# Optimization experiments

Measured on AMD Instinct MI355X. Metric: run time of the kernel, lower is better.

Reference implementation:

```python
"""Hybrid streaming-encoder residual block: Conformer convolution module and HGRN2 gated
linear recurrence run as parallel token mixers on the same RMS-normalised input. They share
one combined input projection and are merged by per-channel sigmoid gates (Griffin-style),
followed by one output projection. A squared-ReLU MLP channel mixer and a final RMSNorm
complete the trunk.

Inputs:  x (BATCH, SEQ, D_MODEL) float32 plus learned parameters (see setup_inputs).
Output:  (BATCH, SEQ, D_MODEL).
Every mixer is causal per frame, which is stricter than chunk-causal with CHUNK = 64.
"""
import jax, jax.numpy as jnp
from jax import lax

D_MODEL = 1024
BATCH = 8
SEQ = 4096
DEPTH = 1

CHUNK = 64
CONV_WIDTH = D_MODEL // 2
CONV_KERNEL = 31
HG_WIDTH = D_MODEL // 2
HG_HEAD_DIM = 128
HG_HEADS = HG_WIDTH // HG_HEAD_DIM
D_FF = 4 * D_MODEL
N_BRANCHES = 2
NORM_EPS = 1e-6
LN_EPS = 1e-5
IN_COLS = 2 * CONV_WIDTH + 4 * HG_WIDTH + N_BRANCHES * D_MODEL


def rms_norm(x, w):
    xf = x.astype(jnp.float32)
    y = xf * lax.rsqrt(jnp.mean(xf * xf, axis=-1, keepdims=True) + NORM_EPS)
    return (y * w.astype(jnp.float32)).astype(x.dtype)


def layer_norm(x, w, b):
    xf = x.astype(jnp.float32)
    mu = jnp.mean(xf, axis=-1, keepdims=True)
    xc = xf - mu
    var = jnp.mean(xc * xc, axis=-1, keepdims=True)
    y = xc * lax.rsqrt(var + LN_EPS) * w.astype(jnp.float32) + b.astype(jnp.float32)
    return y.astype(x.dtype)


def split_points():
    sizes = [CONV_WIDTH, CONV_WIDTH, HG_WIDTH, HG_WIDTH, HG_WIDTH, HG_WIDTH, D_MODEL]
    pts, acc = [], 0
    for s in sizes:
        acc += s
        pts.append(acc)
    return pts


def conformer_conv(a, a_gate, dw_w, dw_b, ln_w, ln_b, w_pw, b_pw):
    """GLU -> causal depthwise conv (width 31) -> LayerNorm over channels -> swish -> pointwise."""
    u = a * jax.nn.sigmoid(a_gate)
    u = lax.conv_general_dilated(
        u, dw_w.astype(u.dtype), window_strides=(1,),
        padding=[(CONV_KERNEL - 1, 0)],
        dimension_numbers=("NWC", "WIO", "NWC"),
        feature_group_count=CONV_WIDTH) + dw_b
    u = jax.nn.silu(layer_norm(u, ln_w, ln_b))
    return u @ w_pw + b_pw


def hgrn2_step(state, inp):
    """One chunk of the HGRN2 recurrence S_t = diag(f_t) S_{t-1} + (1 - f_t) i_t^T, o_t = S_t^T q_t.
    state: (B, H, dk, dv); q, k, v, g: (B, H, C, d); g = log f (<= 0)."""
    q, k, v, g = inp
    b = jnp.cumsum(g, axis=2)
    o_inter = jnp.einsum("bhtk,bhkv->bhtv", q * jnp.exp(b), state)
    causal = jnp.tril(jnp.ones((CHUNK, CHUNK), dtype=bool))
    diff = b[:, :, :, None, :] - b[:, :, None, :, :]
    decay = jnp.exp(jnp.where(causal[None, None, :, :, None], diff, -jnp.inf))
    scores = jnp.einsum("bhtk,bhsk,bhtsk->bhts", q, k, decay)
    o = o_inter + jnp.einsum("bhts,bhsv->bhtv", scores, v)
    b_last = b[:, :, -1:, :]
    new_state = jnp.exp(b_last[:, :, 0, :])[..., None] * state + jnp.einsum(
        "bhsk,bhsv->bhkv", k * jnp.exp(b_last - b), v)
    return new_state, o


def hgrn2(q, f_logit, i, g_out, lb, norm_w, w_o):
    """HGRN2 with lower-bounded forget gate, chunkwise over CHUNK frames, head RMSNorm, swish out-gate."""
    B, S, _ = q.shape
    n_chunks = S // CHUNK
    f = lb + (1.0 - lb) * jax.nn.sigmoid(f_logit.astype(jnp.float32))
    log_f = jnp.log(f)
    k = 1.0 - f

    def to_chunks(t):
        return t.astype(jnp.float32).reshape(B, n_chunks, CHUNK, HG_HEADS, HG_HEAD_DIM).transpose(1, 0, 3, 2, 4)

    qs, ks, vs, gs = to_chunks(q), to_chunks(k), to_chunks(i), to_chunks(log_f)
    s0 = jnp.zeros((B, HG_HEADS, HG_HEAD_DIM, HG_HEAD_DIM), jnp.float32)
    _, o = lax.scan(hgrn2_step, s0, (qs, ks, vs, gs))
    o = o.transpose(1, 0, 3, 2, 4).reshape(B, S, HG_HEADS, HG_HEAD_DIM)
    o = o * lax.rsqrt(jnp.mean(o * o, axis=-1, keepdims=True) + NORM_EPS)
    o = o * norm_w.astype(jnp.float32).reshape(HG_HEADS, HG_HEAD_DIM)
    o = o.reshape(B, S, HG_WIDTH) * jax.nn.silu(g_out.astype(jnp.float32))
    return o.astype(q.dtype) @ w_o


def setup_inputs(seed: int = 0) -> dict:
    key = jax.random.key(seed)
    ks = jax.random.split(key, 17)

    def nrm(k, shape, scale):
        return jax.random.normal(k, shape, jnp.float32) * scale

    return {
        "x": nrm(ks[0], (BATCH, SEQ, D_MODEL), 1.0),
        "norm_mix_w": 1.0 + nrm(ks[1], (DEPTH, D_MODEL), 0.02),
        "w_in": nrm(ks[2], (DEPTH, D_MODEL, IN_COLS), D_MODEL ** -0.5),
        "dw_conv_w": nrm(ks[3], (DEPTH, CONV_KERNEL, 1, CONV_WIDTH), CONV_KERNEL ** -0.5),
        "dw_conv_b": nrm(ks[4], (DEPTH, CONV_WIDTH), 0.02),
        "conv_ln_w": 1.0 + nrm(ks[5], (DEPTH, CONV_WIDTH), 0.02),
        "conv_ln_b": nrm(ks[6], (DEPTH, CONV_WIDTH), 0.02),
        "w_conv_out": nrm(ks[7], (DEPTH, CONV_WIDTH, D_MODEL), CONV_WIDTH ** -0.5),
        "b_conv_out": nrm(ks[8], (DEPTH, D_MODEL), 0.02),
        "hgrn_lb": nrm(ks[9], (DEPTH + 1, HG_WIDTH), 0.1),
        "hgrn_norm_w": 1.0 + nrm(ks[10], (DEPTH, HG_WIDTH), 0.02),
        "w_hgrn_out": nrm(ks[11], (DEPTH, HG_WIDTH, D_MODEL), HG_WIDTH ** -0.5),
        "w_out": nrm(ks[12], (DEPTH, D_MODEL, D_MODEL), D_MODEL ** -0.5),
        "norm_mlp_w": 1.0 + nrm(ks[13], (DEPTH, D_MODEL), 0.02),
        "w_mlp_up": nrm(ks[14], (DEPTH, D_MODEL, D_FF), D_MODEL ** -0.5),
        "w_mlp_down": nrm(ks[15], (DEPTH, D_FF, D_MODEL), D_FF ** -0.5),
        "norm_final_w": 1.0 + nrm(ks[16], (D_MODEL,), 0.02),
    }


def reference(x, norm_mix_w, w_in, dw_conv_w, dw_conv_b, conv_ln_w, conv_ln_b,
              w_conv_out, b_conv_out, hgrn_lb, hgrn_norm_w, w_hgrn_out, w_out,
              norm_mlp_w, w_mlp_up, w_mlp_down, norm_final_w):
    lower_bounds = jnp.cumsum(jax.nn.softmax(hgrn_lb.astype(jnp.float32), axis=0), axis=0)
    pts = split_points()
    for l in range(DEPTH):
        h = rms_norm(x, norm_mix_w[l])
        proj = h @ w_in[l]
        a, a_gate, hq, hf, hi, hg, gate_a, gate_b = jnp.split(proj, pts, axis=-1)
        y_conv = conformer_conv(a, a_gate, dw_conv_w[l], dw_conv_b[l], conv_ln_w[l], conv_ln_b[l],
                                w_conv_out[l], b_conv_out[l])
        y_rec = hgrn2(hq, hf, hi, hg, lower_bounds[l], hgrn_norm_w[l], w_hgrn_out[l])
        y = jax.nn.sigmoid(gate_a) * y_conv + jax.nn.sigmoid(gate_b) * y_rec
        x = x + y @ w_out[l]
        h = rms_norm(x, norm_mlp_w[l])
        x = x + jnp.square(jax.nn.relu(h @ w_mlp_up[l])) @ w_mlp_down[l]
    return rms_norm(x, norm_final_w)
```

## Files before the change

### kernel.hip

```cpp
#include <hip/hip_runtime.h>
#include <hip/hip_cooperative_groups.h>
#include <cstdio>
#include <cstdint>
namespace cg = cooperative_groups;

#ifndef MK_N_LAUNCHES
#define MK_N_LAUNCHES 1
#endif

#define LAS __attribute__((address_space(3)))
typedef unsigned short bf16_t;
typedef short bf16x8 __attribute__((ext_vector_type(8)));
typedef float f32x4 __attribute__((ext_vector_type(4)));
typedef float f32x2 __attribute__((ext_vector_type(2)));
typedef unsigned u32x4 __attribute__((ext_vector_type(4)));
typedef unsigned u32x2 __attribute__((ext_vector_type(2)));
typedef __bf16 bf16x2v __attribute__((ext_vector_type(2)));

__device__ __forceinline__ unsigned pk_bf16(float lo, float hi) { f32x2 v = {lo, hi}; bf16x2v b = __builtin_convertvector(v, bf16x2v); return __builtin_bit_cast(unsigned, b); }
__device__ __forceinline__ float bf_lo(unsigned w) { return __uint_as_float(w << 16); }
__device__ __forceinline__ float bf_hi(unsigned w) { return __uint_as_float(w & 0xffff0000u); }
__device__ __forceinline__ float sigm(float x) { return __builtin_amdgcn_rcpf(1.0f + __expf(-x)); }
__device__ __forceinline__ float wave_sum(float v) {
#pragma unroll
// ... 71 lines not shown
        for (int t = 0; t < nt; t += 2) {
            const bool last = (t == nt - 2);
            const char* a1 = cA + (size_t)(t + 1) * kstep;
            const char* a2 = last ? nA : cA + (size_t)(t + 2) * kstep; const char* b2 = last ? nB : cB + (size_t)(t + 2) * kstep;
            const char* a3 = a2 + kstep; const char* b3 = b2 + kstep;
            PG8_LDB(B0, 0, 0); PG8_LDB(B1, 0, 1); PG8_SCHED; PG8_LDA(At, 0, 0); PG8_STAGE(PG8_SA(1, 1), a1 + hstep, voffA);
            PG8_WAIT_V(8); PG8_WAIT_L(0); PG8_BAR; PG8_MMA(0, 0, At, B0); PG8_MMA(0, 1, At, B1); PG8_BAR; PG8_SCHED;
            PG8_LDA(At, 0, 1); PG8_STAGE(PG8_SB(0, 0), b2, voffB); PG8_STAGE(PG8_SB(0, 1), b2 + hstep, voffB); PG8_STAGE(PG8_SA(0, 0), a2, voffA);
            PG8_WAIT_V(8); PG8_WAIT_L(0); PG8_BAR; PG8_MMA(1, 0, At, B0); PG8_MMA(1, 1, At, B1); PG8_BAR; PG8_SCHED;
            PG8_LDB(B0, 1, 0); PG8_LDB(B1, 1, 1); PG8_SCHED; PG8_LDA(At, 1, 0); PG8_STAGE(PG8_SA(0, 1), a2 + hstep, voffA);
            PG8_WAIT_V(8); PG8_WAIT_L(0); PG8_BAR; PG8_MMA(0, 0, At, B0); PG8_MMA(0, 1, At, B1); PG8_BAR; PG8_SCHED;
            PG8_LDA(At, 1, 1); PG8_STAGE(PG8_SB(1, 0), b3, voffB); PG8_STAGE(PG8_SB(1, 1), b3 + hstep, voffB); PG8_STAGE(PG8_SA(1, 0), a3, voffA);
            PG8_WAIT_V(8); PG8_WAIT_L(0); PG8_BAR; PG8_MMA(1, 0, At, B0); PG8_MMA(1, 1, At, B1); PG8_BAR; PG8_SCHED;
            if constexpr (Epi::MID > 0) { if (t + 2 == Epi::MID) { int fr_ = fr, fq_ = fq; asm volatile("" : "+v"(fr_), "+v"(fq_)); E.mid(acc, cur, wr, wc, fr_, fq_); } }
        }
        if constexpr (ALIGN_EPI) { if (wr == 0) PG8_BAR; }
        { int fr_ = fr, fq_ = fq; asm volatile("" : "+v"(fr_), "+v"(fq_)); E(acc, cur, wr, wc, fr_, fq_); }
        if (!has_next) break;
#pragma unroll
        for (int a = 0; a < 2; ++a)
#pragma unroll
            for (int b = 0; b < 2; ++b)
#pragma unroll
                for (int m = 0; m < 4; ++m)
#pragma unroll
                    for (int n = 0; n < 2; ++n) acc[a][b][m][n] = (f32x4){0.f, 0.f, 0.f, 0.f};
        cur = nxt; cA = nA; cB = nB; ++ui;
        if constexpr (ALIGN_EPI) { if (wr == 1) PG8_BAR; }
    }
    PG8_WAIT_V(0);
    if constexpr (!ALIGN_EPI) { if (wr == 0) PG8_BAR; }
    PG8_BAR;
#undef PG8_SA
#undef PG8_SB
#undef PG8_STAGE
#undef PG8_LDA
#undef PG8_LDB
#undef PG8_MMA
#undef PG8_WAIT_V
#undef PG8_WAIT_L
#undef PG8_BAR
#undef PG8_SCHED
}
}

constexpr int NWAVES = 8, NTHR = 512;
constexpr int BATCH = 8, SEQ = 4096, D = 1024, M = BATCH * SEQ;
constexpr int CW = 512, HW = 512, HD = 128, NH = 4, FF = 4096, CK = 31, CH = 64, NCH = SEQ / CH;
constexpr int INC = 5120;
constexpr int NUNIT = BATCH * NCH * NH;
constexpr float NORM_EPS = 1e-6f, LN_EPS = 1e-5f;
constexpr float SS_SCALE = 16777216.0f, SS_INV = 1.0f / (16777216.0f * 1024.0f);

constexpr size_t MiB = 1u << 20;
constexpr size_t WS_RSTD1 = 1 * MiB;
constexpr size_t WS_SS2 = 1 * MiB + 256 * 1024;
constexpr size_t WS_SS3 = 1 * MiB + 512 * 1024;
constexpr size_t WS_DCH = 2 * MiB;
constexpr size_t WS_WIN = 4 * MiB;
constexpr size_t WS_WCAT = 14 * MiB;
constexpr size_t WS_WOUT = 16 * MiB;
constexpr size_t WS_WUP = 18 * MiB;
constexpr size_t WS_WDN = 26 * MiB;
constexpr size_t WS_XB = 34 * MiB;
constexpr size_t WS_SCH = WS_XB, WS_X1B = WS_XB;
constexpr size_t WS_U = 98 * MiB;
constexpr size_t WS_Q = 130 * MiB, WS_G = 162 * MiB, WS_V = 194 * MiB, WS_SG = 226 * MiB;
constexpr size_t WS_RAT = 258 * MiB, WS_GB = 322 * MiB;
constexpr size_t WS_YA = 386 * MiB;
constexpr size_t WS_Y = 98 * MiB;
constexpr size_t WS_HID = 98 * MiB;
constexpr size_t WS_END = 450 * MiB;
static_assert(WS_HID + (size_t)M * FF * 2 <= WS_YA + (size_t)M * D * 2 && WS_YA + (size_t)M * D * 2 == WS_END, "ws map");

constexpr int LDS_BYTES = 147456;

using pg8::Unit; using pg8::BM; using pg8::HALF;

struct EpiProj {
    static constexpr bool PERM = true; static constexpr int MID = 0;
    const float* rstd; const float* lbp; bf16_t *U, *Q, *G, *V, *SG, *RAT, *GB;
    __device__ __forceinline__ void operator()(const f32x4 (&acc)[2][2][4][2], const Unit& u, int wr, int wc, int fr, int fq) const {
        const int row0 = u.pm * BM + wr * 64 + fr, cw = wc * 32 + 8 * fq, pn = u.pn;
        if (pn < 4) {
#pragma unroll
            for (int ai = 0; ai < 2; ++ai)
#pragma unroll
                for (int m = 0; m < 4; ++m) { const int row = row0 + ai * HALF + m * 16; const float rs = rstd[row];
                    const f32x4 a0 = acc[ai][0][m][0] * rs, g0 = acc[ai][1][m][0] * rs, a1 = acc[ai][0][m][1] * rs, g1 = acc[ai][1][m][1] * rs;
                    u32x4 w; w.x = pk_bf16(a0[0] * sigm(g0[0]), a0[1] * sigm(g0[1])); w.y = pk_bf16(a0[2] * sigm(g0[2]), a0[3] * sigm(g0[3]));
                    w.z = pk_bf16(a1[0] * sigm(g1[0]), a1[1] * sigm(g1[1])); w.w = pk_bf16(a1[2] * sigm(g1[2]), a1[3] * sigm(g1[3]));
                    *(u32x4*)(U + (size_t)row * CW + pn * 128 + cw) = w; }
        } else if (pn < 12) {
            const int mode = (pn - 4) >> 1, cb = ((pn - 4) & 1) * 256;
            bf16_t* dst = Q + (size_t)mode * ((size_t)M * HW);
            if (mode == 1) {
#pragma unroll
                for (int bj = 0; bj < 2; ++bj) { const int c = cb + bj * HALF + cw;
                    const f32x4 l0a = *(const f32x4*)(lbp + c), l0b = *(const f32x4*)(lbp + c + 4), l1a = *(const f32x4*)(lbp + HW + c), l1b = *(const f32x4*)(lbp + HW + c + 4);
                    f32x4 lba, lbb;
#pragma unroll
                    for (int j = 0; j < 4; ++j) { lba[j] = sigm(l0a[j] - l1a[j]); lbb[j] = sigm(l0b[j] - l1b[j]); }
#pragma unroll
                    for (int ai = 0; ai < 2; ++ai)
#pragma unroll
                        for (int m = 0; m < 4; ++m) { const int row = row0 + ai * HALF + m * 16; const float rs = rstd[row];
                            f32x4 z0 = acc[ai][bj][m][0] * rs, z1 = acc[ai][bj][m][1] * rs;
#pragma unroll
                            for (int j = 0; j < 4; ++j) { z0[j] = __logf(lba[j] + (1.0f - lba[j]) * sigm(z0[j])); z1[j] = __logf(lbb[j] + (1.0f - lbb[j]) * sigm(z1[j])); }
                            u32x4 w; w.x = pk_bf16(z0[0], z0[1]); w.y = pk_bf16(z0[2], z0[3]); w.z = pk_bf16(z1[0], z1[1]); w.w = pk_bf16(z1[2], z1[3]);
                            *(u32x4*)(dst + (size_t)row * HW + c) = w; } }
            } else {
#pragma unroll
                for (int ai = 0; ai < 2; ++ai)
#pragma unroll
                    for (int m = 0; m < 4; ++m) { const int row = row0 + ai * HALF + m * 16; const float rs = rstd[row];
#pragma unroll
                        for (int bj = 0; bj < 2; ++bj) { f32x4 z0 = acc[ai][bj][m][0] * rs, z1 = acc[ai][bj][m][1] * rs;
                            if (mode == 3) {
#pragma unroll
                                for (int j = 0; j < 4; ++j) { z0[j] = z0[j] * sigm(z0[j]); z1[j] = z1[j] * sigm(z1[j]); } }
                            u32x4 w; w.x = pk_bf16(z0[0], z0[1]); w.y = pk_bf16(z0[2], z0[3]); w.z = pk_bf16(z1[0], z1[1]); w.w = pk_bf16(z1[2], z1[3]);
                            *(u32x4*)(dst + (size_t)row * HW + cb + bj * HALF + cw) = w; } }
            }
        } else {
            const int cb = (pn - 12) * 128 + cw;
#pragma unroll
            for (int ai = 0; ai < 2; ++ai)
#pragma unroll
                for (int m = 0; m < 4; ++m) { const int row = row0 + ai * HALF + m * 16; const float rs = rstd[row]; f32x4 r0, r1, b0, b1;
#pragma unroll
                    for (int j = 0; j < 4; ++j) {
                        { const float za = fminf(fmaxf(acc[ai][0][m][0][j] * rs, -30.f), 30.f), zb = fminf(fmaxf(acc[ai][1][m][0][j] * rs, -30.f), 30.f);
                          const float ea = 1.0f + __expf(-za), eb = 1.0f + __expf(-zb); b0[j] = __builtin_amdgcn_rcpf(eb); r0[j] = eb * __builtin_amdgcn_rcpf(ea); }
                        { const float za = fminf(fmaxf(acc[ai][0][m][1][j] * rs, -30.f), 30.f), zb = fminf(fmaxf(acc[ai][1][m][1][j] * rs, -30.f), 30.f);
                          const float ea = 1.0f + __expf(-za), eb = 1.0f + __expf(-zb); b1[j] = __builtin_amdgcn_rcpf(eb); r1[j] = eb * __builtin_amdgcn_rcpf(ea); } }
                    u32x4 w; w.x = pk_bf16(r0[0], r0[1]); w.y = pk_bf16(r0[2], r0[3]); w.z = pk_bf16(r1[0], r1[1]); w.w = pk_bf16(r1[2], r1[3]);
                    *(u32x4*)(RAT + (size_t)row * D + cb) = w;
                    w.x = pk_bf16(b0[0], b0[1]); w.y = pk_bf16(b0[2], b0[3]); w.z = pk_bf16(b1[0], b1[1]); w.w = pk_bf16(b1[2], b1[3]);
                    *(u32x4*)(GB + (size_t)row * D + cb) = w; }
        }
    }
};

struct EpiY {
    static constexpr bool PERM = true; static constexpr int MID = 8;
    const bf16_t* RAT; const bf16_t* GB; const float* bias; bf16_t* Y;
    __device__ __forceinline__ void mid(f32x4 (&acc)[2][2][4][2], const Unit& u, int wr, int wc, int fr, int fq) const {
        const int row0 = u.pm * BM + wr * 64 + fr, col0 = u.pn * BM + wc * 32 + 8 * fq;
#pragma unroll
        for (int bj = 0; bj < 2; ++bj) { const f32x4 b0 = *(const f32x4*)(bias + col0 + bj * HALF), b1 = *(const f32x4*)(bias + col0 + bj * HALF + 4);
#pragma unroll
            for (int ai = 0; ai < 2; ++ai)
#pragma unroll
                for (int m = 0; m < 4; ++m) { const int row = row0 + ai * HALF + m * 16; const u32x4 w = *(const u32x4*)(RAT + (size_t)row * D + col0 + bj * HALF);
                    acc[ai][bj][m][0] = (acc[ai][bj][m][0] + b0) * (f32x4){bf_lo(w.x), bf_hi(w.x), bf_lo(w.y), bf_hi(w.y)};
                    acc[ai][bj][m][1] = (acc[ai][bj][m][1] + b1) * (f32x4){bf_lo(w.z), bf_hi(w.z), bf_lo(w.w), bf_hi(w.w)};
                    if (m & 1) asm volatile("" ::: "memory"); } }
    }
    __device__ __forceinline__ void operator()(const f32x4 (&acc)[2][2][4][2], const Unit& u, int wr, int wc, int fr, int fq) const {
        const int row0 = u.pm * BM + wr * 64 + fr, col0 = u.pn * BM + wc * 32 + 8 * fq;
#pragma unroll
        for (int ai = 0; ai < 2; ++ai)
#pragma unroll
            for (int m = 0; m < 4; ++m) { const int row = row0 + ai * HALF + m * 16;
#pragma unroll
                for (int bj = 0; bj < 2; ++bj) { const u32x4 w = *(const u32x4*)(GB + (size_t)row * D + col0 + bj * HALF);
                    const f32x4 v0 = acc[ai][bj][m][0] * (f32x4){bf_lo(w.x), bf_hi(w.x), bf_lo(w.y), bf_hi(w.y)};
                    const f32x4 v1 = acc[ai][bj][m][1] * (f32x4){bf_lo(w.z), bf_hi(w.z), bf_lo(w.w), bf_hi(w.w)};
                    u32x4 o; o.x = pk_bf16(v0[0], v0[1]); o.y = pk_bf16(v0[2], v0[3]); o.z = pk_bf16(v1[0], v1[1]); o.w = pk_bf16(v1[2], v1[3]);
                    *(u32x4*)(Y + (size_t)row * D + col0 + bj * HALF) = o; }
                asm volatile("" ::: "memory"); }
    }
};

template <bool WITH_BF> struct EpiRes {
    static constexpr bool PERM = false; static constexpr int MID = 0;
    const float* base; float* out; bf16_t* xb; unsigned long long* ss;
    __device__ __forceinline__ void operator()(const f32x4 (&acc)[2][2][4][2], const Unit& u, int wr, int wc, int fr, int fq) const {
        const int row0 = u.pm * BM + wr * 64 + fr, col0 = u.pn * BM + wc * 32 + 4 * fq;
#pragma unroll
        for (int ai = 0; ai < 2; ++ai)
#pragma unroll
            for (int m = 0; m < 4; ++m) { const int row = row0 + ai * HALF + m * 16; const size_t off = (size_t)row * D + col0; float s = 0.f;
#pragma unroll
                for (int bj = 0; bj < 2; ++bj)
#pragma unroll
                    for (int n = 0; n < 2; ++n) { const size_t o2 = off + bj * HALF + n * 16; const f32x4 o = *(const f32x4*)(base + o2) + acc[ai][bj][m][n];
                        *(f32x4*)(out + o2) = o; s += (o[0] * o[0] + o[1] * o[1]) + (o[2] * o[2] + o[3] * o[3]);
                        if (WITH_BF) { u32x2 w; w.x = pk_bf16(o[0], o[1]); w.y = pk_bf16(o[2], o[3]); *(u32x2*)(xb + o2) = w; } }
                s += __shfl_xor(s, 16); s += __shfl_xor(s, 32);
                if (fq == 0) atomicAdd(ss + row, (unsigned long long)(s * SS_SCALE)); }
    }
};

struct EpiUp {
    static constexpr bool PERM = true; static constexpr int MID = 0;
    const unsigned long long* ss; bf16_t* H;
    __device__ __forceinline__ void operator()(const f32x4 (&acc)[2][2][4][2], const Unit& u, int wr, int wc, int fr, int fq) const {
        const int row0 = u.pm * BM + wr * 64 + fr, col0 = u.pn * BM + wc * 32 + 8 * fq;
#pragma unroll
        for (int ai = 0; ai < 2; ++ai)
#pragma unroll
            for (int m = 0; m < 4; ++m) { const int row = row0 + ai * HALF + m * 16; const float rs = rsqrtf((float)ss[row] * SS_INV + NORM_EPS);
#pragma unroll
                for (int bj = 0; bj < 2; ++bj) { f32x4 v0 = acc[ai][bj][m][0] * rs, v1 = acc[ai][bj][m][1] * rs;
#pragma unroll
                    for (int j = 0; j < 4; ++j) { v0[j] = fmaxf(v0[j], 0.f); v1[j] = fmaxf(v1[j], 0.f); }
                    v0 = v0 * v0; v1 = v1 * v1;
                    u32x4 o; o.x = pk_bf16(v0[0], v0[1]); o.y = pk_bf16(v0[2], v0[3]); o.z = pk_bf16(v1[0], v1[1]); o.w = pk_bf16(v1[2], v1[3]);
                    *(u32x4*)(H + (size_t)row * FF + col0 + bj * HALF) = o; } }
    }
};

struct Args { const float* in[17]; float* out; unsigned char* ws; int ph_lo, ph_hi; };

__device__ __forceinline__ void p0_transpose_item(const float* W, int N, bf16_t* WT, int ldk, int k_off, int drow0, const float* scale, LAS float* scr, int k0, int n0, int lane) {
#pragma unroll 8
    for (int i = 0; i < 32; ++i) { const int kk = 2 * i + (lane >> 5); float v = W[(size_t)(k0 + kk) * N + n0 + (lane & 31)]; if (scale) v *= scale[k0 + kk]; scr[kk * 33 + (lane & 31)] = v; }
    asm volatile("s_waitcnt lgkmcnt(0)" ::: "memory");
    const int c = lane & 7;
#pragma unroll
    for (int j = 0; j < 4; ++j) { const int n = (lane >> 3) + 8 * j; const LAS float* s = scr + (8 * c) * 33 + n;
        u32x4 o; o.x = pk_bf16(s[0 * 33], s[1 * 33]); o.y = pk_bf16(s[2 * 33], s[3 * 33]); o.z = pk_bf16(s[4 * 33], s[5 * 33]); o.w = pk_bf16(s[6 * 33], s[7 * 33]);
        *(u32x4*)(WT + (size_t)(drow0 + n) * ldk + k_off + k0 + 8 * c) = o; }
    asm volatile("s_waitcnt lgkmcnt(0)" ::: "memory");
}
__device__ __forceinline__ int win_dest_row(int n) {
    if (n < 512) return 256 * (n >> 7) + (n & 127);
    if (n < 1024) { const int q = n - 512; return 256 * (q >> 7) + 128 + (q & 127); }
    if (n < 3072) return n;
    if (n < 4096) { const int q = n - 3072; return 3072 + 256 * (q >> 7) + (q & 127); }
    const int q = n - 4096; return 3072 + 256 * (q >> 7) + 128 + (q & 127);
}

constexpr int CV_T = 32, CV_IN_ROWS = CV_T + CK - 1  , CV_OUT_OFF = CV_IN_ROWS * CW * 2  ;
__device__ __forceinline__ void conv_item(LAS unsigned char* lds, const bf16_t* U, const float* dw_w, const float* dw_b, const float* ln_w, const float* ln_b, bf16_t* YA, int item, int tid, int wave, int lane) {
    const int b = item >> 7, t0 = (item & 127) * CV_T; const size_t rowb = (size_t)b * SEQ;
    for (int i = tid; i < CV_IN_ROWS * 64; i += NTHR) { const int r = i >> 6, c = i & 63, tok = t0 - (CK - 1) + r;
        u32x4 v = (u32x4){0u, 0u, 0u, 0u}; if (tok >= 0) v = *(const u32x4*)(U + (rowb + tok) * CW + c * 8);
        *(LAS u32x4*)(lds + r * 1024 + c * 16) = v; }
    const int cp = tid & 255, th = tid >> 8, c0 = 2 * cp;
    f32x2 w[CK];
#pragma unroll
    for (int j = 0; j < CK; ++j) w[j] = *(const f32x2*)(dw_w + j * CW + c0);
    const f32x2 bias = *(const f32x2*)(dw_b + c0);
    __syncthreads();
    LAS float* OUT = (LAS float*)(lds + CV_OUT_OFF);
#pragma unroll 1
    for (int sb = 0; sb < 2; ++sb) { const int base = th * 16 + sb * 8;
        unsigned in[38];
#pragma unroll
        for (int r = 0; r < 38; ++r) in[r] = *(const LAS unsigned*)(lds + (base + r) * 1024 + cp * 4);
#pragma unroll
        for (int o = 0; o < 8; ++o) { float a0 = bias.x, a1 = bias.y;
#pragma unroll
            for (int j = 0; j < CK; ++j) { a0 += w[j].x * bf_lo(in[o + j]); a1 += w[j].y * bf_hi(in[o + j]); }
            *(LAS f32x2*)(OUT + (base + o) * CW + c0) = (f32x2){a0, a1}; } }
    __syncthreads();
    const f32x4 lw0 = *(const f32x4*)(ln_w + 4 * lane), lw1 = *(const f32x4*)(ln_w + 256 + 4 * lane), lb0 = *(const f32x4*)(ln_b + 4 * lane), lb1 = *(const f32x4*)(ln_b + 256 + 4 * lane);
#pragma unroll
    for (int tk = 0; tk < 4; ++tk) { const int tok = wave * 4 + tk;
        f32x4 v0 = *(const LAS f32x4*)(OUT + tok * CW + 4 * lane), v1 = *(const LAS f32x4*)(OUT + tok * CW + 256 + 4 * lane);
        const float mean = wave_sum((v0[0] + v0[1]) + (v0[2] + v0[3]) + (v1[0] + v1[1]) + (v1[2] + v1[3])) * (1.0f / CW);
        v0 = v0 - mean; v1 = v1 - mean;
        const float var = wave_sum((v0[0] * v0[0] + v0[1] * v0[1]) + (v0[2] * v0[2] + v0[3] * v0[3]) + (v1[0] * v1[0] + v1[1] * v1[1]) + (v1[2] * v1[2] + v1[3] * v1[3])) * (1.0f / CW);
        const float rstd = rsqrtf(var + LN_EPS);
        v0 = v0 * rstd * lw0 + lb0; v1 = v1 * rstd * lw1 + lb1;
#pragma unroll
        for (int j = 0; j < 4; ++j) { v0[j] = v0[j] * sigm(v0[j]); v1[j] = v1[j] * sigm(v1[j]); }
        bf16_t* o = YA + (rowb + t0 + tok) * D;
        u32x2 p; p.x = pk_bf16(v0[0], v0[1]); p.y = pk_bf16(v0[2], v0[3]); *(u32x2*)(o + 4 * lane) = p;
        p.x = pk_bf16(v1[0], v1[1]); p.y = pk_bf16(v1[2], v1[3]); *(u32x2*)(o + 256 + 4 * lane) = p; }
    __syncthreads();
}

constexpr int HG_PS = 0, HG_TS = 72  , HG_NS = 136  ;
constexpr int HA_KT = 4096, HA_VT = HA_KT + 128 * HG_TS * 2;
constexpr int HC_QN = 4096, HC_KN = HC_QN + 64 * HG_NS * 2, HC_VT = HC_KN + 64 * HG_NS * 2, HC_SSQ = HC_VT + 128 * HG_TS * 2;

__device__ __forceinline__ void hgrn_a_unit(LAS unsigned char* lds, const bf16_t* G, const bf16_t* V, float* ACH, float* DCH, int unit, int wave, int lane) {
    const int h = unit & 3; const size_t row0 = (size_t)(unit >> 2) * CH; const int ch = 2 * lane, tg = wave;
    LAS float* PS = (LAS float*)(lds + HG_PS);
    unsigned gw[8], vw[8];
#pragma unroll
    for (int i = 0; i < 8; ++i) { const size_t off = (row0 + tg * 8 + i) * HW + h * HD + ch; gw[i] = *(const unsigned*)(G + off); vw[i] = *(const unsigned*)(V + off); }
    float bl0[8], bl1[8]; float s0 = 0.f, s1 = 0.f;
#pragma unroll
    for (int i = 0; i < 8; ++i) { s0 += bf_lo(gw[i]); s1 += bf_hi(gw[i]); bl0[i] = s0; bl1[i] = s1; }
    *(LAS f32x2*)(PS + tg * HD + ch) = (f32x2){s0, s1};
    __syncthreads();
    float pre0 = 0.f, pre1 = 0.f, tot0 = 0.f, tot1 = 0.f;
#pragma unroll
    for (int j = 0; j < 8; ++j) { const f32x2 p = *(const LAS f32x2*)(PS + j * HD + ch); tot0 += p.x; tot1 += p.y; if (j < tg) { pre0 += p.x; pre1 += p.y; } }
    float k0[8], k1[8];
#pragma unroll
// ... 26 lines not shown
        for (int c = 0; c < NCH; ++c) { const size_t unit = (size_t)((b * NCH + c) * NH + h);
            u32x2 w; w.x = pk_bf16(S[0], S[1]); w.y = pk_bf16(S[2], S[3]); *(u32x2*)(SCH + unit * (HD * HD) + e4 * 4) = w;
            const f32x4 a = *(const f32x4*)(ACH + unit * (HD * HD) + e4 * 4), d = *(const f32x4*)(DCH + unit * HD + dk4);
            S = d * S + a; }
    }
}

__device__ __forceinline__ void hgrn_c_unit(LAS unsigned char* lds, const bf16_t* Q, const bf16_t* G, const bf16_t* V, const bf16_t* SG, const bf16_t* SCH, const float* norm_w, bf16_t* YA, int unit, int wave, int lane) {
    const int h = unit & 3; const size_t row0 = (size_t)(unit >> 2) * CH; const int ch = 2 * lane, tg = wave;
    LAS float* PS = (LAS float*)(lds + HG_PS);
    unsigned gw[8], qw[8], vw[8];
#pragma unroll
    for (int i = 0; i < 8; ++i) { const size_t off = (row0 + tg * 8 + i) * HW + h * HD + ch; gw[i] = *(const unsigned*)(G + off); qw[i] = *(const unsigned*)(Q + off); vw[i] = *(const unsigned*)(V + off); }
    float bl0[8], bl1[8]; float s0 = 0.f, s1 = 0.f;
#pragma unroll
    for (int i = 0; i < 8; ++i) { s0 += bf_lo(gw[i]); s1 += bf_hi(gw[i]); bl0[i] = s0; bl1[i] = s1; }
    *(LAS f32x2*)(PS + tg * HD + ch) = (f32x2){s0, s1};
    __syncthreads();
    float pre0 = 0.f, pre1 = 0.f;
#pragma unroll
    for (int j = 0; j < 7; ++j) { const f32x2 p = *(const LAS f32x2*)(PS + j * HD + ch); if (j < tg) { pre0 += p.x; pre1 += p.y; } }
#pragma unroll
    for (int i = 0; i < 8; ++i) { const float b0 = pre0 + bl0[i], b1 = pre1 + bl1[i];
        const unsigned qn = pk_bf16(bf_lo(qw[i]) * __expf(b0), bf_hi(qw[i]) * __expf(b1));
        const unsigned kn = pk_bf16((1.0f - __expf(bf_lo(gw[i]))) * __expf(-b0), (1.0f - __expf(bf_hi(gw[i]))) * __expf(-b1));
        *(LAS unsigned*)(lds + HC_QN + ((tg * 8 + i) * HG_NS + ch) * 2) = qn; *(LAS unsigned*)(lds + HC_KN + ((tg * 8 + i) * HG_NS + ch) * 2) = kn; }
    u32x4 w;
    w.x = (vw[0] & 0xffffu) | (vw[1] << 16); w.y = (vw[2] & 0xffffu) | (vw[3] << 16); w.z = (vw[4] & 0xffffu) | (vw[5] << 16); w.w = (vw[6] & 0xffffu) | (vw[7] << 16); *(LAS u32x4*)(lds + HC_VT + (ch * HG_TS + tg * 8) * 2) = w;
    w.x = (vw[0] >> 16) | (vw[1] & 0xffff0000u); w.y = (vw[2] >> 16) | (vw[3] & 0xffff0000u); w.z = (vw[4] >> 16) | (vw[5] & 0xffff0000u); w.w = (vw[6] >> 16) | (vw[7] & 0xffff0000u); *(LAS u32x4*)(lds + HC_VT + ((ch + 1) * HG_TS + tg * 8) * 2) = w;
    __syncthreads();
    const int i16 = lane & 15, kq = lane >> 4, tt = wave >> 1, dh = wave & 1;
    bf16x8 qf[4];
#pragma unroll
    for (int ks = 0; ks < 4; ++ks) qf[ks] = *(const LAS bf16x8*)(lds + HC_QN + ((16 * tt + i16) * HG_NS + 32 * ks + 8 * kq) * 2);
    f32x4 pt[4];
#pragma unroll
    for (int st = 0; st < 4; ++st) { pt[st] = (f32x4){0.f, 0.f, 0.f, 0.f};
        if (st <= tt) {
#pragma unroll
            for (int ks = 0; ks < 4; ++ks) { const bf16x8 kf = *(const LAS bf16x8*)(lds + HC_KN + ((16 * st + i16) * HG_NS + 32 * ks + 8 * kq) * 2); pt[st] = __builtin_amdgcn_mfma_f32_16x16x32_bf16(kf, qf[ks], pt[st], 0, 0, 0); }
            if (st == tt) {
#pragma unroll
                for (int r = 0; r < 4; ++r) if (4 * kq + r > i16) pt[st][r] = 0.f; } } }
    bf16x8 pf[2];
#pragma unroll
    for (int p = 0; p < 2; ++p) { u32x4 t; t.x = pk_bf16(pt[2 * p][0], pt[2 * p][1]); t.y = pk_bf16(pt[2 * p][2], pt[2 * p][3]); t.z = pk_bf16(pt[2 * p + 1][0], pt[2 * p + 1][1]); t.w = pk_bf16(pt[2 * p + 1][2], pt[2 * p + 1][3]); pf[p] = __builtin_bit_cast(bf16x8, t); }
    f32x4 o[4]; float ssq = 0.f;
    const bf16_t* Su = SCH + (size_t)unit * (HD * HD);
#pragma unroll
    for (int dvt = 0; dvt < 4; ++dvt) { const int dv0 = 16 * (4 * dh + dvt); f32x4 acc = (f32x4){0.f, 0.f, 0.f, 0.f};
#pragma unroll
        for (int ks = 0; ks < 4; ++ks) { const bf16x8 sf = *(const bf16x8*)(Su + (dv0 + i16) * HD + 32 * ks + 8 * kq); acc = __builtin_amdgcn_mfma_f32_16x16x32_bf16(sf, qf[ks], acc, 0, 0, 0); }
#pragma unroll
        for (int p = 0; p < 2; ++p) if (2 * p <= tt) { const u32x2 lo = *(const LAS u32x2*)(lds + HC_VT + ((dv0 + i16) * HG_TS + 32 * p + 4 * kq) * 2), hi = *(const LAS u32x2*)(lds + HC_VT + ((dv0 + i16) * HG_TS + 32 * p + 16 + 4 * kq) * 2);
            const u32x4 t = (u32x4){lo.x, lo.y, hi.x, hi.y}; acc = __builtin_amdgcn_mfma_f32_16x16x32_bf16(__builtin_bit_cast(bf16x8, t), pf[p], acc, 0, 0, 0); }
        o[dvt] = acc; ssq += (acc[0] * acc[0] + acc[1] * acc[1]) + (acc[2] * acc[2] + acc[3] * acc[3]); }
    ssq += __shfl_xor(ssq, 16); ssq += __shfl_xor(ssq, 32);
    LAS float* SSQ = (LAS float*)(lds + HC_SSQ);
    if (kq == 0) SSQ[dh * 64 + 16 * tt + i16] = ssq;
    __syncthreads();
    const float rstd = rsqrtf((SSQ[16 * tt + i16] + SSQ[64 + 16 * tt + i16]) * (1.0f / HD) + NORM_EPS);
    const size_t row = row0 + 16 * tt + i16;
#pragma unroll
    for (int dvt = 0; dvt < 4; ++dvt) { const int col = h * HD + 16 * (4 * dh + dvt) + 4 * kq;
        const f32x4 nw = *(const f32x4*)(norm_w + col); const u32x2 sg = *(const u32x2*)(SG + row * HW + col);
        const f32x4 v = o[dvt] * rstd * nw * (f32x4){bf_lo(sg.x), bf_hi(sg.x), bf_lo(sg.y), bf_hi(sg.y)};
        u32x2 p; p.x = pk_bf16(v[0], v[1]); p.y = pk_bf16(v[2], v[3]); *(u32x2*)(YA + row * D + CW + col) = p; }
    __syncthreads();
}

__global__ void __launch_bounds__(NTHR, 2) mk_fwd(Args args) {
    extern __shared__ __attribute__((aligned(16))) unsigned char lds_raw[];
    LAS unsigned char* lds = (LAS unsigned char*)lds_raw;
    const int tid = threadIdx.x, lane = tid & 63, wave = __builtin_amdgcn_readfirstlane(tid >> 6);
    const int G = gridDim.x, bx = blockIdx.x;
    unsigned char* ws = args.ws;
    const float* x = args.in[0];
    float* out = args.out;
    const int lo = args.ph_lo, hi = args.ph_hi;
#ifndef PH_MASK
#define PH_MASK 0x3ff
#endif
#define IN(k) (((PH_MASK >> (k)) & 1) && lo <= (k) && (k) < hi)
#define SEAM(k) do { if (IN(k) && IN((k) + 1)) { cg::this_grid().sync(); } } while (0)

    if (IN(0)) {
        const int gw = bx * NWAVES + wave, NGW = G * NWAVES;
        { unsigned long long* z = (unsigned long long*)(ws + WS_SS2); for (int i = bx * NTHR + tid; i < 2 * M; i += G * NTHR) z[i] = 0ull; }
        LAS float* scr = (LAS float*)(lds + wave * 16384);
        constexpr int I_IN = (D / 64) * (INC / 32), I_PW = (CW / 64) * (D / 32), I_HO = I_PW, I_O = (D / 64) * (D / 32), I_UP = (D / 64) * (FF / 32), I_DN = (FF / 64) * (D / 32);
        constexpr int NITEMS = I_IN + I_PW + I_HO + I_O + I_UP + I_DN;
        for (int it = gw; it < NITEMS; it += NGW) {
            int r = it;
            if (r < I_IN) { const int nb = INC / 32, k0 = 64 * (r / nb), n0 = 32 * (r % nb); p0_transpose_item(args.in[2], INC, (bf16_t*)(ws + WS_WIN), D, 0, win_dest_row(n0), args.in[1], scr, k0, n0, lane); continue; } r -= I_IN;
            if (r < I_PW) { const int nb = D / 32, k0 = 64 * (r / nb), n0 = 32 * (r % nb); p0_transpose_item(args.in[7], D, (bf16_t*)(ws + WS_WCAT), D, 0, n0, nullptr, scr, k0, n0, lane); continue; } r -= I_PW;
            if (r < I_HO) { const int nb = D / 32, k0 = 64 * (r / nb), n0 = 32 * (r % nb); p0_transpose_item(args.in[11], D, (bf16_t*)(ws + WS_WCAT), D, CW, n0, nullptr, scr, k0, n0, lane); continue; } r -= I_HO;
            if (r < I_O) { const int nb = D / 32, k0 = 64 * (r / nb), n0 = 32 * (r % nb); p0_transpose_item(args.in[12], D, (bf16_t*)(ws + WS_WOUT), D, 0, n0, nullptr, scr, k0, n0, lane); continue; } r -= I_O;
            if (r < I_UP) { const int nb = FF / 32, k0 = 64 * (r / nb), n0 = 32 * (r % nb); p0_transpose_item(args.in[14], FF, (bf16_t*)(ws + WS_WUP), D, 0, n0, args.in[13], scr, k0, n0, lane); continue; } r -= I_UP;
            { const int nb = D / 32, k0 = 64 * (r / nb), n0 = 32 * (r % nb); p0_transpose_item(args.in[15], D, (bf16_t*)(ws + WS_WDN), FF, 0, n0, nullptr, scr, k0, n0, lane); }
        }
        bf16_t* XB = (bf16_t*)(ws + WS_XB); float* RS = (float*)(ws + WS_RSTD1);
        for (int m = gw; m < M; m += NGW) { const f32x4* xr = (const f32x4*)(x + (size_t)m * D) + lane; f32x4 v[4]; float s = 0.f;
#pragma unroll
            for (int j = 0; j < 4; ++j) { v[j] = xr[64 * j]; s += (v[j][0] * v[j][0] + v[j][1] * v[j][1]) + (v[j][2] * v[j][2] + v[j][3] * v[j][3]); }
            s = wave_sum(s); if (lane == 0) RS[m] = rsqrtf(s * (1.0f / D) + NORM_EPS);
            u32x2* o8 = (u32x2*)(XB + (size_t)m * D) + lane;
#pragma unroll
            for (int j = 0; j < 4; ++j) { u32x2 p; p.x = pk_bf16(v[j][0], v[j][1]); p.y = pk_bf16(v[j][2], v[j][3]); o8[64 * j] = p; } }
        __syncthreads();
    }
    SEAM(0);
    if (IN(1)) {
        pg8::Gemm g{(const bf16_t*)(ws + WS_XB), (const bf16_t*)(ws + WS_WIN), M, INC, D}; pg8::StaticOrder S; S.init(M, INC, G, bx);
        EpiProj E{(const float*)(ws + WS_RSTD1), args.in[9], (bf16_t*)(ws + WS_U), (bf16_t*)(ws + WS_Q), (bf16_t*)(ws + WS_G), (bf16_t*)(ws + WS_V), (bf16_t*)(ws + WS_SG), (bf16_t*)(ws + WS_RAT), (bf16_t*)(ws + WS_GB)};
        pg8::gemm_phase<EpiProj>(lds, g, S, E);
    }
    SEAM(1);
    if (IN(2)) {
        for (int it = bx; it < M / CV_T; it += G) conv_item(lds, (const bf16_t*)(ws + WS_U), args.in[3], args.in[4], args.in[5], args.in[6], (bf16_t*)(ws + WS_YA), it, tid, wave, lane);
        for (int it = bx; it < NUNIT; it += G) hgrn_a_unit(lds, (const bf16_t*)(ws + WS_G), (const bf16_t*)(ws + WS_V), out, (float*)(ws + WS_DCH), it, wave, lane);
    }
    SEAM(2);
    if (IN(3)) hgrn_b_scan(out, (const float*)(ws + WS_DCH), (bf16_t*)(ws + WS_SCH), bx * NTHR + tid, G * NTHR);
    SEAM(3);
    if (IN(4)) {
        for (int it = bx; it < NUNIT; it += G) hgrn_c_unit(lds, (const bf16_t*)(ws + WS_Q), (const bf16_t*)(ws + WS_G), (const bf16_t*)(ws + WS_V), (const bf16_t*)(ws + WS_SG), (const bf16_t*)(ws + WS_SCH), args.in[10], (bf16_t*)(ws + WS_YA), it, wave, lane);
    }
    SEAM(4);
    if (IN(5)) {
        pg8::Gemm g{(const bf16_t*)(ws + WS_YA), (const bf16_t*)(ws + WS_WCAT), M, D, D}; pg8::StaticOrder S; S.init(M, D, G, bx);
        EpiY E{(const bf16_t*)(ws + WS_RAT), (const bf16_t*)(ws + WS_GB), args.in[8], (bf16_t*)(ws + WS_Y)};
        pg8::gemm_phase<EpiY>(lds, g, S, E);
    }
    SEAM(5);
    if (IN(6)) {
        pg8::Gemm g{(const bf16_t*)(ws + WS_Y), (const bf16_t*)(ws + WS_WOUT), M, D, D}; pg8::StaticOrder S; S.init(M, D, G, bx);
        EpiRes<true> E{x, out, (bf16_t*)(ws + WS_X1B), (unsigned long long*)(ws + WS_SS2)};
        pg8::gemm_phase<EpiRes<true>>(lds, g, S, E);
    }
    SEAM(6);
    if (IN(7)) {
        pg8::Gemm g{(const bf16_t*)(ws + WS_X1B), (const bf16_t*)(ws + WS_WUP), M, FF, D}; pg8::StaticOrder S; S.init(M, FF, G, bx);
        EpiUp E{(const unsigned long long*)(ws + WS_SS2), (bf16_t*)(ws + WS_HID)};
        pg8::gemm_phase<EpiUp>(lds, g, S, E);
    }
    SEAM(7);
    if (IN(8)) {
        pg8::Gemm g{(const bf16_t*)(ws + WS_HID), (const bf16_t*)(ws + WS_WDN), M, D, FF}; pg8::StaticOrder S; S.init(M, D, G, bx);
        EpiRes<false> E{out, out, nullptr, (unsigned long long*)(ws + WS_SS3)};
        pg8::gemm_phase<EpiRes<false>>(lds, g, S, E);
    }
    SEAM(8);
    if (IN(9)) {
        const int gw = bx * NWAVES + wave, NGW = G * NWAVES; const unsigned long long* ss = (const unsigned long long*)(ws + WS_SS3); const float* wf = args.in[16];
        f32x4 wv[4];
#pragma unroll
        for (int j = 0; j < 4; ++j) wv[j] = *((const f32x4*)wf + lane + 64 * j);
        for (int m = gw; m < M; m += NGW) { f32x4* xr = (f32x4*)(out + (size_t)m * D) + lane; const float rs = rsqrtf((float)ss[m] * SS_INV + NORM_EPS);
#pragma unroll
            for (int j = 0; j < 4; ++j) xr[64 * j] = xr[64 * j] * rs * wv[j]; }
    }
#undef IN
#undef SEAM
}

extern "C" void kernel_launch(void* const* d_in, const int* in_sizes, int n_in, void* d_out, int out_size, void* d_ws, size_t ws_size, hipStream_t stream) {
    static int grid = 0;
    if (grid == 0) {
        if (n_in != 17 || in_sizes[0] != M * D || out_size != M * D || ws_size < WS_END) { fprintf(stderr, "kernel_launch: unexpected shapes (n_in %d, in0 %d, out %d, ws %zu)\n", n_in, n_in > 0 ? in_sizes[0] : -1, out_size, ws_size); grid = -1; return; }
        int dev = 0, cus = 0, per_cu = 0;
        if (hipGetDevice(&dev) != hipSuccess || hipDeviceGetAttribute(&cus, hipDeviceAttributeMultiprocessorCount, dev) != hipSuccess) { grid = -1; return; }
        if (hipFuncSetAttribute((const void*)mk_fwd, hipFuncAttributeMaxDynamicSharedMemorySize, LDS_BYTES) != hipSuccess) { fprintf(stderr, "kernel_launch: hipFuncSetAttribute failed\n"); grid = -1; return; }
        if (hipOccupancyMaxActiveBlocksPerMultiprocessor(&per_cu, (const void*)mk_fwd, NTHR, LDS_BYTES) != hipSuccess || per_cu < 1) { fprintf(stderr, "kernel_launch: occupancy query gave %d\n", per_cu); per_cu = 1; }
        (void)hipGetLastError();
        grid = cus * per_cu;
    }
    if (grid < 0) return;
    Args a{};
    for (int i = 0; i < 17; ++i) a.in[i] = (const float*)d_in[i];
    a.out = (float*)d_out; a.ws = (unsigned char*)d_ws;
#if MK_N_LAUNCHES == 1
    a.ph_lo = 0; a.ph_hi = 10;
    void* kargs[] = {&a};
    hipError_t e = hipLaunchCooperativeKernel((const void*)mk_fwd, dim3(grid), dim3(NTHR), kargs, LDS_BYTES, stream);
    if (e != hipSuccess) fprintf(stderr, "cooperative launch failed: %s (grid %d)\n", hipGetErrorString(e), grid);
#else
    for (int p = 0; p < 10; ++p) { a.ph_lo = p; a.ph_hi = p + 1; hipLaunchKernelGGL(mk_fwd, dim3(grid), dim3(NTHR), LDS_BYTES, stream, a); }
#endif
}
```

Baseline: 1.611 ms.

## Replace grid sync with hierarchical per-XCD atomic barrier and batch epilogue loads

Replaces cooperative-groups grid sync between phases with a custom two-level barrier: blocks first count arrivals per XCD, then one leader per XCD joins a top-level counter. The barrier words live at the start of the workspace and are zeroed by a memset before each launch. Separately, the GEMM epilogues now load rstd, RAT, GB, residual and sum-of-squares values into registers up front so the loads overlap. The new barrier risks hangs, which are bounded by a spin cap and timeout flag. It also risks overlap with workspace data at offset zero, and the batched loads raise register pressure.

Result: faster. 1.398 ms (-13.3%).

```diff
diff --git a/kernel.hip b/kernel.hip
--- a/kernel.hip
+++ b/kernel.hip
@@ -177,11 +177,17 @@
     const float* rstd; const float* lbp; bf16_t *U, *Q, *G, *V, *SG, *RAT, *GB;
     __device__ __forceinline__ void operator()(const f32x4 (&acc)[2][2][4][2], const Unit& u, int wr, int wc, int fr, int fq) const {
         const int row0 = u.pm * BM + wr * 64 + fr, cw = wc * 32 + 8 * fq, pn = u.pn;
+        float rsv[2][4];
+#pragma unroll
+        for (int ai = 0; ai < 2; ++ai)
+#pragma unroll
+            for (int m = 0; m < 4; ++m) rsv[ai][m] = rstd[row0 + ai * HALF + m * 16];
+        asm volatile("" ::: "memory");
         if (pn < 4) {
 #pragma unroll
             for (int ai = 0; ai < 2; ++ai)
 #pragma unroll
-                for (int m = 0; m < 4; ++m) { const int row = row0 + ai * HALF + m * 16; const float rs = rstd[row];
+                for (int m = 0; m < 4; ++m) { const int row = row0 + ai * HALF + m * 16; const float rs = rsv[ai][m];
                     const f32x4 a0 = acc[ai][0][m][0] * rs, g0 = acc[ai][1][m][0] * rs, a1 = acc[ai][0][m][1] * rs, g1 = acc[ai][1][m][1] * rs;
                     u32x4 w; w.x = pk_bf16(a0[0] * sigm(g0[0]), a0[1] * sigm(g0[1])); w.y = pk_bf16(a0[2] * sigm(g0[2]), a0[3] * sigm(g0[3]));
                     w.z = pk_bf16(a1[0] * sigm(g1[0]), a1[1] * sigm(g1[1])); w.w = pk_bf16(a1[2] * sigm(g1[2]), a1[3] * sigm(g1[3]));
@@ -199,7 +205,7 @@
 #pragma unroll
                     for (int ai = 0; ai < 2; ++ai)
 #pragma unroll
-                        for (int m = 0; m < 4; ++m) { const int row = row0 + ai * HALF + m * 16; const float rs = rstd[row];
+                        for (int m = 0; m < 4; ++m) { const int row = row0 + ai * HALF + m * 16; const float rs = rsv[ai][m];
                             f32x4 z0 = acc[ai][bj][m][0] * rs, z1 = acc[ai][bj][m][1] * rs;
 #pragma unroll
                             for (int j = 0; j < 4; ++j) { z0[j] = __logf(lba[j] + (1.0f - lba[j]) * sigm(z0[j])); z1[j] = __logf(lbb[j] + (1.0f - lbb[j]) * sigm(z1[j])); }
@@ -209,7 +215,7 @@
 #pragma unroll
                 for (int ai = 0; ai < 2; ++ai)
 #pragma unroll
-                    for (int m = 0; m < 4; ++m) { const int row = row0 + ai * HALF + m * 16; const float rs = rstd[row];
+                    for (int m = 0; m < 4; ++m) { const int row = row0 + ai * HALF + m * 16; const float rs = rsv[ai][m];
 #pragma unroll
                         for (int bj = 0; bj < 2; ++bj) { f32x4 z0 = acc[ai][bj][m][0] * rs, z1 = acc[ai][bj][m][1] * rs;
                             if (mode == 3) {
@@ -223,7 +229,7 @@
 #pragma unroll
             for (int ai = 0; ai < 2; ++ai)
 #pragma unroll
-                for (int m = 0; m < 4; ++m) { const int row = row0 + ai * HALF + m * 16; const float rs = rstd[row]; f32x4 r0, r1, b0, b1;
+                for (int m = 0; m < 4; ++m) { const int row = row0 + ai * HALF + m * 16; const float rs = rsv[ai][m]; f32x4 r0, r1, b0, b1;
 #pragma unroll
                     for (int j = 0; j < 4; ++j) {
                         { const float za = fminf(fmaxf(acc[ai][0][m][0][j] * rs, -30.f), 30.f), zb = fminf(fmaxf(acc[ai][1][m][0][j] * rs, -30.f), 30.f);
@@ -243,29 +249,43 @@
     const bf16_t* RAT; const bf16_t* GB; const float* bias; bf16_t* Y;
     __device__ __forceinline__ void mid(f32x4 (&acc)[2][2][4][2], const Unit& u, int wr, int wc, int fr, int fq) const {
         const int row0 = u.pm * BM + wr * 64 + fr, col0 = u.pn * BM + wc * 32 + 8 * fq;
+        u32x4 rw[2][4][2];
+#pragma unroll
+        for (int ai = 0; ai < 2; ++ai)
+#pragma unroll
+            for (int m = 0; m < 4; ++m)
+#pragma unroll
+                for (int bj = 0; bj < 2; ++bj) rw[ai][m][bj] = *(const u32x4*)(RAT + (size_t)(row0 + ai * HALF + m * 16) * D + col0 + bj * HALF);
 #pragma unroll
         for (int bj = 0; bj < 2; ++bj) { const f32x4 b0 = *(const f32x4*)(bias + col0 + bj * HALF), b1 = *(const f32x4*)(bias + col0 + bj * HALF + 4);
 #pragma unroll
             for (int ai = 0; ai < 2; ++ai)
 #pragma unroll
-                for (int m = 0; m < 4; ++m) { const int row = row0 + ai * HALF + m * 16; const u32x4 w = *(const u32x4*)(RAT + (size_t)row * D + col0 + bj * HALF);
+                for (int m = 0; m < 4; ++m) { const u32x4 w = rw[ai][m][bj];
                     acc[ai][bj][m][0] = (acc[ai][bj][m][0] + b0) * (f32x4){bf_lo(w.x), bf_hi(w.x), bf_lo(w.y), bf_hi(w.y)};
-                    acc[ai][bj][m][1] = (acc[ai][bj][m][1] + b1) * (f32x4){bf_lo(w.z), bf_hi(w.z), bf_lo(w.w), bf_hi(w.w)};
-                    if (m & 1) asm volatile("" ::: "memory"); } }
+                    acc[ai][bj][m][1] = (acc[ai][bj][m][1] + b1) * (f32x4){bf_lo(w.z), bf_hi(w.z), bf_lo(w.w), bf_hi(w.w)}; } }
+        asm volatile("" ::: "memory");
     }
     __device__ __forceinline__ void operator()(const f32x4 (&acc)[2][2][4][2], const Unit& u, int wr, int wc, int fr, int fq) const {
         const int row0 = u.pm * BM + wr * 64 + fr, col0 = u.pn * BM + wc * 32 + 8 * fq;
+        u32x4 gw[2][4][2];
 #pragma unroll
         for (int ai = 0; ai < 2; ++ai)
 #pragma unroll
+            for (int m = 0; m < 4; ++m)
+#pragma unroll
+                for (int bj = 0; bj < 2; ++bj) gw[ai][m][bj] = *(const u32x4*)(GB + (size_t)(row0 + ai * HALF + m * 16) * D + col0 + bj * HALF);
+        asm volatile("" ::: "memory");
+#pragma unroll
+        for (int ai = 0; ai < 2; ++ai)
+#pragma unroll
             for (int m = 0; m < 4; ++m) { const int row = row0 + ai * HALF + m * 16;
 #pragma unroll
-                for (int bj = 0; bj < 2; ++bj) { const u32x4 w = *(const u32x4*)(GB + (size_t)row * D + col0 + bj * HALF);
+                for (int bj = 0; bj < 2; ++bj) { const u32x4 w = gw[ai][m][bj];
                     const f32x4 v0 = acc[ai][bj][m][0] * (f32x4){bf_lo(w.x), bf_hi(w.x), bf_lo(w.y), bf_hi(w.y)};
                     const f32x4 v1 = acc[ai][bj][m][1] * (f32x4){bf_lo(w.z), bf_hi(w.z), bf_lo(w.w), bf_hi(w.w)};
                     u32x4 o; o.x = pk_bf16(v0[0], v0[1]); o.y = pk_bf16(v0[2], v0[3]); o.z = pk_bf16(v1[0], v1[1]); o.w = pk_bf16(v1[2], v1[3]);
-                    *(u32x4*)(Y + (size_t)row * D + col0 + bj * HALF) = o; }
-                asm volatile("" ::: "memory"); }
+                    *(u32x4*)(Y + (size_t)row * D + col0 + bj * HALF) = o; } }
     }
 };
 
@@ -275,17 +295,27 @@
     __device__ __forceinline__ void operator()(const f32x4 (&acc)[2][2][4][2], const Unit& u, int wr, int wc, int fr, int fq) const {
         const int row0 = u.pm * BM + wr * 64 + fr, col0 = u.pn * BM + wc * 32 + 4 * fq;
 #pragma unroll
-        for (int ai = 0; ai < 2; ++ai)
+        for (int ai = 0; ai < 2; ++ai) {
+            f32x4 bv[4][2][2];
+#pragma unroll
+            for (int m = 0; m < 4; ++m)
+#pragma unroll
+                for (int bj = 0; bj < 2; ++bj)
+#pragma unroll
+                    for (int n = 0; n < 2; ++n) bv[m][bj][n] = *(const f32x4*)(base + (size_t)(row0 + ai * HALF + m * 16) * D + col0 + bj * HALF + n * 16);
+            asm volatile("" ::: "memory");
 #pragma unroll
             for (int m = 0; m < 4; ++m) { const int row = row0 + ai * HALF + m * 16; const size_t off = (size_t)row * D + col0; float s = 0.f;
 #pragma unroll
                 for (int bj = 0; bj < 2; ++bj)
 #pragma unroll
-                    for (int n = 0; n < 2; ++n) { const size_t o2 = off + bj * HALF + n * 16; const f32x4 o = *(const f32x4*)(base + o2) + acc[ai][bj][m][n];
+                    for (int n = 0; n < 2; ++n) { const size_t o2 = off + bj * HALF + n * 16; const f32x4 o = bv[m][bj][n] + acc[ai][bj][m][n];
                         *(f32x4*)(out + o2) = o; s += (o[0] * o[0] + o[1] * o[1]) + (o[2] * o[2] + o[3] * o[3]);
                         if (WITH_BF) { u32x2 w; w.x = pk_bf16(o[0], o[1]); w.y = pk_bf16(o[2], o[3]); *(u32x2*)(xb + o2) = w; } }
                 s += __shfl_xor(s, 16); s += __shfl_xor(s, 32);
                 if (fq == 0) atomicAdd(ss + row, (unsigned long long)(s * SS_SCALE)); }
+            asm volatile("" ::: "memory");
+        }
     }
 };
 
@@ -294,10 +324,16 @@
     const unsigned long long* ss; bf16_t* H;
     __device__ __forceinline__ void operator()(const f32x4 (&acc)[2][2][4][2], const Unit& u, int wr, int wc, int fr, int fq) const {
         const int row0 = u.pm * BM + wr * 64 + fr, col0 = u.pn * BM + wc * 32 + 8 * fq;
+        unsigned long long sv[2][4];
 #pragma unroll
         for (int ai = 0; ai < 2; ++ai)
 #pragma unroll
-            for (int m = 0; m < 4; ++m) { const int row = row0 + ai * HALF + m * 16; const float rs = rsqrtf((float)ss[row] * SS_INV + NORM_EPS);
+            for (int m = 0; m < 4; ++m) sv[ai][m] = ss[row0 + ai * HALF + m * 16];
+        asm volatile("" ::: "memory");
+#pragma unroll
+        for (int ai = 0; ai < 2; ++ai)
+#pragma unroll
+            for (int m = 0; m < 4; ++m) { const int row = row0 + ai * HALF + m * 16; const float rs = rsqrtf((float)sv[ai][m] * SS_INV + NORM_EPS);
 #pragma unroll
                 for (int bj = 0; bj < 2; ++bj) { f32x4 v0 = acc[ai][bj][m][0] * rs, v1 = acc[ai][bj][m][1] * rs;
 #pragma unroll
@@ -307,6 +343,68 @@
                     *(u32x4*)(H + (size_t)row * FF + col0 + bj * HALF) = o; } }
     }
 };
+
+
+#define XB_TMO      128
+#define XB_XCNT(j)  (256  + 64 * (j))
+#define XB_XSUB(j)  (1280 + 64 * (j))
+#define XB_XGEN(j)  (2304 + 64 * (j))
+#define XB_TOP      3328
+#define XB_TOPGEN   3392
+#define XCD_BAR_WORDS 3456
+#define XB_SPIN_CAP (1u << 18)
+__device__ __forceinline__ unsigned xb_ld(unsigned* p)              { return __hip_atomic_load(p, __ATOMIC_RELAXED, __HIP_MEMORY_SCOPE_AGENT); }
+__device__ __forceinline__ unsigned xb_add(unsigned* p, unsigned v) { return __hip_atomic_fetch_add(p, v, __ATOMIC_RELAXED, __HIP_MEMORY_SCOPE_AGENT); }
+__device__ __forceinline__ unsigned xb_xcc_id() { return (unsigned)__builtin_amdgcn_s_getreg((3 << 11) | 20) & 0xFu; }
+#define XB_SPIN(cond, bar) do { unsigned _sp = 0; while (cond) { __builtin_amdgcn_s_sleep(1); \
+    if ((++_sp & 255u) == 0u) { if (xb_ld(&(bar)[XB_TMO])) break; if (_sp > XB_SPIN_CAP) { atomicAdd(&(bar)[XB_TMO], 1u); break; } } } } while (0)
+struct XcdBarrier { unsigned* bar; unsigned x; volatile LAS unsigned* st; };
+__device__ __forceinline__ XcdBarrier xcd_barrier_post(unsigned* bar, volatile LAS unsigned* st) {
+    XcdBarrier b; b.bar = bar; b.x = xb_xcc_id(); b.st = st;
+    if (threadIdx.x == 0) (void)xb_add(&bar[XB_XCNT(b.x)], 1u);
+    return b;
+}
+__device__ __forceinline__ void xcd_barrier_complete(unsigned* bar, unsigned x, unsigned& nloc, unsigned& nx) {
+    const unsigned G = gridDim.x * gridDim.y * gridDim.z;
+    unsigned sum, cnt, mine, sp = 0u;
+    for (;;) {
+        sum = 0u; cnt = 0u; mine = 0u;
+#pragma unroll
+        for (unsigned j = 0; j < 16; ++j) { const unsigned c = xb_ld(&bar[XB_XCNT(j)]); sum += c; cnt += (c > 0u) ? 1u : 0u; mine = (j == x) ? c : mine; }
+        if (sum == G) break;
+        __builtin_amdgcn_s_sleep(1);
+        if ((++sp & 255u) == 0u) { if (xb_ld(&bar[XB_TMO])) break; if (sp > XB_SPIN_CAP) { atomicAdd(&bar[XB_TMO], 1u); break; } }
+    }
+    nloc = mine > 0u ? mine : 1u; nx = cnt > 0u ? cnt : 1u;
+}
+__device__ __forceinline__ void xcd_barrier(const XcdBarrier& b) {
+    asm volatile("s_waitcnt vmcnt(0)" ::: "memory");
+    __syncthreads();
+    if (threadIdx.x == 0) {
+        unsigned* bar = b.bar;
+        __builtin_amdgcn_s_waitcnt(0);
+        unsigned nloc = b.st[0], nx = b.st[1];
+        if (nloc == 0u) { xcd_barrier_complete(bar, b.x, nloc, nx); b.st[0] = nloc; b.st[1] = nx; }
+        const unsigned old = xb_add(&bar[XB_XSUB(b.x)], 1u);
+        const unsigned gen = old / nloc;
+        if (old + 1u == (gen + 1u) * nloc) {
+            __builtin_amdgcn_fence(__ATOMIC_RELEASE, "agent");
+            asm volatile("s_waitcnt vmcnt(0)" ::: "memory");
+            const unsigned og = xb_add(&bar[XB_TOP], 1u);
+            const unsigned tg = og / nx;
+            if (og + 1u == (tg + 1u) * nx) xb_add(&bar[XB_TOPGEN], 1u);
+            else XB_SPIN(xb_ld(&bar[XB_TOPGEN]) == tg, bar);
+            __builtin_amdgcn_fence(__ATOMIC_ACQUIRE, "agent");
+            xb_add(&bar[XB_XGEN(b.x)], 1u);
+            asm volatile("s_waitcnt vmcnt(0)" ::: "memory");
+        } else {
+            XB_SPIN(xb_ld(&bar[XB_XGEN(b.x)]) == gen, bar);
+            __builtin_amdgcn_fence(__ATOMIC_ACQUIRE, "agent");
+            asm volatile("s_waitcnt vmcnt(0)" ::: "memory");
+        }
+    }
+    __syncthreads();
+}
 
 struct Args { const float* in[17]; float* out; unsigned char* ws; int ph_lo, ph_hi; };
 
@@ -499,7 +597,13 @@
 #define PH_MASK 0x3ff
 #endif
 #define IN(k) (((PH_MASK >> (k)) & 1) && lo <= (k) && (k) < hi)
-#define SEAM(k) do { if (IN(k) && IN((k) + 1)) { cg::this_grid().sync(); } } while (0)
+#define SEAM(k) do { if (IN(k) && IN((k) + 1)) { xcd_barrier(bar); } } while (0)
+    volatile LAS unsigned* MISC = (volatile LAS unsigned*)(lds + 131072);
+    if (tid < 4) MISC[tid] = 0u;
+    __syncthreads();
+    XcdBarrier bar; bar.bar = (unsigned*)ws; bar.x = 0; bar.st = nullptr;
+    if (hi - lo > 1) bar = xcd_barrier_post((unsigned*)ws, MISC);
+    if (lo < 0) cg::this_grid().sync();
 
     if (IN(0)) {
         const int gw = bx * NWAVES + wave, NGW = G * NWAVES;
@@ -598,6 +702,7 @@
     a.out = (float*)d_out; a.ws = (unsigned char*)d_ws;
 #if MK_N_LAUNCHES == 1
     a.ph_lo = 0; a.ph_hi = 10;
+    if (hipMemsetAsync(d_ws, 0, 16384, stream) != hipSuccess) { fprintf(stderr, "kernel_launch: memset of barrier words failed\n"); return; }
     void* kargs[] = {&a};
     hipError_t e = hipLaunchCooperativeKernel((const void*)mk_fwd, dim3(grid), dim3(NTHR), kargs, LDS_BYTES, stream);
     if (e != hipSuccess) fprintf(stderr, "cooperative launch failed: %s (grid %d)\n", hipGetErrorString(e), grid);
```
